# Kernel tuning notes

Measured on AMD Instinct MI355X. Metric: run time of the kernel, lower is better.

Reference implementation:

```python
"""Two-layer hybrid decoder trunk (interleaved + parallel token mixers).

Layer 0 (even): macaron half-SwiGLU -> [multi-scale causal pooling mixer || chunked causal
spatial-gating mixer] as parallel head groups of one combined projection -> half-SwiGLU.
Layer 1 (odd):  macaron half-SwiGLU -> S5 complex-diagonal MIMO SSM (associative scan) + GLU
-> half-SwiGLU.
Every sub-layer: RMSNorm -> adaLN shift/scale from c -> f -> RMSNorm -> gated residual add.

Inputs:  x (BATCH, SEQ, D_MODEL) float32, c (BATCH, D_MODEL) float32, plus weights.
Output:  (BATCH, SEQ, D_MODEL).
"""
import math
import jax, jax.numpy as jnp
from jax import lax

D_MODEL = 1024
BATCH = 8
SEQ = 2048
DEPTH = 2

F32 = jnp.float32
EPS = 1e-6
N_SUB = 3
D_FF = ((8 * D_MODEL // 3 + 127) // 128) * 128
FFN_RES_WEIGHT = 0.5
D_MIX = D_MODEL
POOL_WINDOWS = (2, 4, 8, 16)
N_POOL = len(POOL_WINDOWS)
POOL_WIDTH = D_MIX // 2
POOL_GD = POOL_WIDTH // N_POOL
SGU_WIDTH = D_MIX // 2
SGU_HEADS = 4
SGU_HD = SGU_WIDTH // SGU_HEADS
CHUNK = 128
SSM_WIDTH = D_MIX
SSM_GROUP = 16
SSM_GROUPS = SSM_WIDTH // SSM_GROUP
SSM_STATE = 64
DT_MIN = 1e-3
DT_MAX = 1e-1
N_EVEN = (DEPTH + 1) // 2
N_ODD = DEPTH // 2


def rmsnorm(x, g):
    xf = x.astype(F32)
    y = xf * lax.rsqrt(jnp.mean(xf * xf, axis=-1, keepdims=True) + EPS)
    return (y * g.astype(F32)).astype(x.dtype)


def sublayer(x, fn, mod_k, g_pre, g_post, res_weight):
    shift, scale, gate = mod_k[:, 0, None, :], mod_k[:, 1, None, :], mod_k[:, 2, None, :]
    h = rmsnorm(x, g_pre) * (1.0 + scale) + shift
    y = rmsnorm(fn(h), g_post)
    return x + res_weight * gate * y


def swiglu(h, w_in, w_out):
    a, b = jnp.split(h @ w_in, 2, axis=-1)
    return (jax.nn.silu(a) * b) @ w_out


def pool_mixer(a, w_group, ch_scale):
    s_len = a.shape[1]
    cs = jnp.cumsum(a.astype(F32), axis=1)
    pos = jnp.arange(1, s_len + 1, dtype=F32)[None, :, None]
    diffs = []
    for g, w in enumerate(POOL_WINDOWS):
        sl = slice(g * POOL_GD, (g + 1) * POOL_GD)
        c_g = cs[..., sl]
        lagged = jnp.pad(c_g, ((0, 0), (w, 0), (0, 0)))[:, :s_len]
        mean = (c_g - lagged) / jnp.minimum(pos, float(w))
        diffs.append(mean - a[..., sl].astype(F32))
    d = jnp.stack(diffs, axis=2).astype(a.dtype)
    y = jnp.einsum('bsgi,gio->bsgo', d, w_group)
    return y.reshape(a.shape) * ch_scale


def sgu_mixer(z, ln_g, ln_b, w_s, b_s):
    u, v = jnp.split(z, 2, axis=-1)
    bsz, s_len, _ = u.shape
    vf = v.astype(F32).reshape(bsz, s_len, SGU_HEADS, SGU_HD)
    mu = jnp.mean(vf, axis=-1, keepdims=True)
    var = jnp.mean(jnp.square(vf - mu), axis=-1, keepdims=True)
    vn = ((vf - mu) * lax.rsqrt(var + EPS)).reshape(bsz, s_len, SGU_WIDTH) * ln_g + ln_b
    vn = vn.astype(u.dtype).reshape(bsz, s_len // CHUNK, CHUNK, SGU_HEADS, SGU_HD)
    causal = jnp.tril(jnp.ones((CHUNK, CHUNK), dtype=bool))
    w = jnp.where(causal[None], w_s, 0.0)
    s = jnp.einsum('hts,bcshd->bcthd', w, vn) + b_s.T[None, None, :, :, None]
    return u * s.reshape(bsz, s_len, SGU_WIDTH)


def s5_mixer(u, lam_re, lam_im, b_re, b_im, c_re, c_im, d_skip, log_dt, w_glu):
    bsz, s_len, _ = u.shape
    lam = lax.complex(lam_re.astype(F32), lam_im.astype(F32))
    dt = jnp.exp(log_dt.astype(F32))[:, None]
    lam_bar = jnp.exp(lam * dt)
    bmat = lax.complex(b_re.astype(F32), b_im.astype(F32))
    b_bar = ((lam_bar - 1.0) / lam)[..., None] * bmat
    cmat = lax.complex(c_re.astype(F32), c_im.astype(F32))
    uf = u.astype(F32)
    ug = uf.reshape(bsz, s_len, SSM_GROUPS, SSM_GROUP).astype(jnp.complex64)
    bu = jnp.einsum('gpn,bsgn->bsgp', b_bar, ug)
    a_seq = jnp.broadcast_to(lam_bar, (1, s_len) + lam_bar.shape)

    def combine(left, right):
        a_l, x_l = left
        a_r, x_r = right
        return a_r * a_l, a_r * x_l + x_r

    _, states = lax.associative_scan(combine, (a_seq, bu), axis=1)
    y = jnp.einsum('gnp,bsgp->bsgn', cmat, states).real.reshape(bsz, s_len, SSM_WIDTH)
    y = y + d_skip.astype(F32) * uf
    g = jax.nn.gelu(y).astype(u.dtype)
    a, b = jnp.split(g @ w_glu, 2, axis=-1)
    return a * jax.nn.sigmoid(b)


def setup_inputs(seed: int = 0) -> dict:
    key = jax.random.key(seed)
    ks = iter(jax.random.split(key, 32))

    def nrm(shape, scale):
        return jax.random.normal(next(ks), shape, F32) * scale

    D = D_MODEL
    x = nrm((BATCH, SEQ, D), 1.0)
    c = nrm((BATCH, D), 1.0)
    ada_w = nrm((DEPTH, D, N_SUB * 3 * D), 0.5 * D ** -0.5)
    ada_b = nrm((DEPTH, N_SUB * 3 * D), 0.02)
    norm_pre = 1.0 + nrm((DEPTH, N_SUB, D), 0.02)
    norm_post = 1.0 + nrm((DEPTH, N_SUB, D), 0.02)
    ffn_w_in = nrm((DEPTH, 2, D, 2 * D_FF), D ** -0.5)
    ffn_w_out = nrm((DEPTH, 2, D_FF, D), D_FF ** -0.5)
    ab_w_in = nrm((N_EVEN, D, POOL_WIDTH + 2 * SGU_WIDTH), D ** -0.5)
    pool_w = nrm((N_EVEN, N_POOL, POOL_GD, POOL_GD), POOL_GD ** -0.5)
    pool_scale = 1.0 + nrm((N_EVEN, POOL_WIDTH), 0.1)
    sgu_ln_g = 1.0 + nrm((N_EVEN, SGU_WIDTH), 0.02)
    sgu_ln_b = nrm((N_EVEN, SGU_WIDTH), 0.02)
    sgu_w = nrm((N_EVEN, SGU_HEADS, CHUNK, CHUNK), 0.5 * CHUNK ** -0.5)
    sgu_b = 1.0 + nrm((N_EVEN, SGU_HEADS, CHUNK), 0.02)
    ab_w_out = nrm((N_EVEN, POOL_WIDTH + SGU_WIDTH, D), (POOL_WIDTH + SGU_WIDTH) ** -0.5)
    ssm_w_in = nrm((N_ODD, D, SSM_WIDTH), D ** -0.5)
    n_idx = jnp.arange(SSM_STATE, dtype=F32)
    ssm_lam_re = -0.5 + nrm((N_ODD, SSM_GROUPS, SSM_STATE), 0.01)
    ssm_lam_im = jnp.pi * n_idx + nrm((N_ODD, SSM_GROUPS, SSM_STATE), 0.01)
    ssm_b_re = nrm((N_ODD, SSM_GROUPS, SSM_STATE, SSM_GROUP), (2 * SSM_GROUP) ** -0.5)
    ssm_b_im = nrm((N_ODD, SSM_GROUPS, SSM_STATE, SSM_GROUP), (2 * SSM_GROUP) ** -0.5)
    ssm_c_re = nrm((N_ODD, SSM_GROUPS, SSM_GROUP, SSM_STATE), SSM_STATE ** -0.5)
    ssm_c_im = nrm((N_ODD, SSM_GROUPS, SSM_GROUP, SSM_STATE), SSM_STATE ** -0.5)
    ssm_d = nrm((N_ODD, SSM_WIDTH), 1.0)
    ssm_log_dt = jax.random.uniform(next(ks), (N_ODD, SSM_GROUPS), F32,
                                    math.log(DT_MIN), math.log(DT_MAX))
    ssm_w_glu = nrm((N_ODD, SSM_WIDTH, 2 * D), SSM_WIDTH ** -0.5)
    return {'x': x, 'c': c, 'ada_w': ada_w, 'ada_b': ada_b,
            'norm_pre': norm_pre, 'norm_post': norm_post,
            'ffn_w_in': ffn_w_in, 'ffn_w_out': ffn_w_out,
            'ab_w_in': ab_w_in, 'pool_w': pool_w, 'pool_scale': pool_scale,
            'sgu_ln_g': sgu_ln_g, 'sgu_ln_b': sgu_ln_b, 'sgu_w': sgu_w, 'sgu_b': sgu_b,
            'ab_w_out': ab_w_out, 'ssm_w_in': ssm_w_in,
            'ssm_lam_re': ssm_lam_re, 'ssm_lam_im': ssm_lam_im,
            'ssm_b_re': ssm_b_re, 'ssm_b_im': ssm_b_im,
            'ssm_c_re': ssm_c_re, 'ssm_c_im': ssm_c_im,
            'ssm_d': ssm_d, 'ssm_log_dt': ssm_log_dt, 'ssm_w_glu': ssm_w_glu}


def reference(x, c, ada_w, ada_b, norm_pre, norm_post, ffn_w_in, ffn_w_out,
              ab_w_in, pool_w, pool_scale, sgu_ln_g, sgu_ln_b, sgu_w, sgu_b, ab_w_out,
              ssm_w_in, ssm_lam_re, ssm_lam_im, ssm_b_re, ssm_b_im, ssm_c_re, ssm_c_im,
              ssm_d, ssm_log_dt, ssm_w_glu):
    cond = jax.nn.silu(c)
    for l in range(DEPTH):
        mod = (cond @ ada_w[l] + ada_b[l]).reshape(-1, N_SUB, 3, D_MODEL)
        i = l // 2

        x = sublayer(x, lambda h: swiglu(h, ffn_w_in[l, 0], ffn_w_out[l, 0]),
                     mod[:, 0], norm_pre[l, 0], norm_post[l, 0], FFN_RES_WEIGHT)

        if l % 2 == 0:
            def mix(h):
                z = h @ ab_w_in[i]
                y_a = pool_mixer(z[..., :POOL_WIDTH], pool_w[i], pool_scale[i])
                y_b = sgu_mixer(jax.nn.gelu(z[..., POOL_WIDTH:]), sgu_ln_g[i], sgu_ln_b[i],
                                sgu_w[i], sgu_b[i])
                return jnp.concatenate([y_a, y_b], axis=-1) @ ab_w_out[i]
        else:
            def mix(h):
                return s5_mixer(h @ ssm_w_in[i], ssm_lam_re[i], ssm_lam_im[i],
                                ssm_b_re[i], ssm_b_im[i], ssm_c_re[i], ssm_c_im[i],
                                ssm_d[i], ssm_log_dt[i], ssm_w_glu[i])
        x = sublayer(x, mix, mod[:, 1], norm_pre[l, 1], norm_post[l, 1], 1.0)

        x = sublayer(x, lambda h: swiglu(h, ffn_w_in[l, 1], ffn_w_out[l, 1]),
                     mod[:, 2], norm_pre[l, 2], norm_post[l, 2], FFN_RES_WEIGHT)
    return x
```

## Files before the change

kernel.hip:

```cpp
#include <hip/hip_runtime.h>
#include <hip/hip_cooperative_groups.h>
#include <cstdio>
#include <cstdint>
namespace cg = cooperative_groups;
namespace pg8 {
#define PG8_LAS __attribute__((address_space(3)))
typedef unsigned short bf16_t;
typedef short bf16x8 __attribute__((ext_vector_type(8)));
typedef float f32x4 __attribute__((ext_vector_type(4)));
typedef unsigned u32x4 __attribute__((ext_vector_type(4)));
constexpr int BM = 256, BK = 64, HALF = 128, HTB = HALF * BK * 2  , STAGE_BYTES = 8 * HTB, NXCD = 8, WGM = 8;

__host__ __device__ __forceinline__ int lds_byte(int r, int c) { const int st = (r >> 4) * 2 + (c >> 5), rr = r & 15, cc = c & 31, ob = rr * 64 + cc * 2; return st * 1024 + (ob ^ (((ob >> 9) & 1) << 5)); }
__host__ __device__ __forceinline__ void stage_rc(int b, int& R, int& C) { const int st = b / 1024, sb = b % 1024, swz = sb ^ (((sb >> 9) & 1) << 5); R = (st >> 1) * 16 + swz / 64; C = (st & 1) * 32 + (swz % 64) / 2; }
__host__ __device__ __forceinline__ int perm32(int rho) { const int n = rho >> 4, i = rho & 15; return 8 * (i >> 2) + 4 * n + (i & 3); }

struct Unit { int pm, pn; };
struct Gemm { const bf16_t* A; const bf16_t* Bt; int M, N, K; };

struct StaticOrder {
    int nM, nN, nwg, G, c;
    __host__ __device__ void init(int M, int N, int G_, int c_) { nM = M / BM; nN = N / BM; nwg = nM * nN; G = G_; c = c_; }
    __host__ __device__ bool next(int i, Unit& u) const {
        const long L = (long)i * G + c; if (L >= nwg) return false;
// ... 191 lines not shown
        } else {
            XB_SPIN(xb_ld(&bar[XB_XGEN(b.x)]) == gen, bar);
            __builtin_amdgcn_fence(__ATOMIC_ACQUIRE, "agent");
            asm volatile("s_waitcnt vmcnt(0)" ::: "memory");
        }
    }
    __syncthreads();
}


#ifndef MK_PER_PHASE
#define MK_PER_PHASE 0
#endif
#define PROBE_MASK 0u
#define PROBE_N 0
#define PROBE_SYNC 0

constexpr int T_ = 16384, D_ = 1024, DFF = 2816, SEQ = 2048;
constexpr float EPS = 1e-6f;
constexpr size_t MiB = 1u << 20;
constexpr size_t WS_MOD = 0, WS_BAR = 768 * 1024, WS_LAML = 1 * MiB, WS_MW = 2 * MiB, WS_V = 14 * MiB, WS_WIN = 18 * MiB, WS_WOUT = 62 * MiB, WS_ABIN = 84 * MiB,
                 WS_ABOUT = 87 * MiB, WS_SSMIN = 89 * MiB, WS_GLU = 91 * MiB, WS_SMALL = 95 * MiB, WS_H = 96 * MiB, WS_F = 128 * MiB, WS_ACT = 160 * MiB,
                 WS_END = 248 * MiB;
constexpr size_t WS_Z = WS_ACT, WS_YCAT = WS_ACT + 48 * MiB;
constexpr size_t WS_U = WS_ACT, WS_YI = WS_ACT + 32 * MiB, WS_XS = WS_ACT + 64 * MiB, WS_G = WS_H, WS_SST = WS_F;
constexpr int LDS_BYTES = 135168;
constexpr int NPH = 24;

struct Args { const float* in[26]; float* out; unsigned char* ws; int ph_lo, ph_hi; };

__device__ __forceinline__ float wave_sum(float v) {
#pragma unroll
    for (int o = 1; o < 64; o <<= 1) v += __shfl_xor(v, o);
    return v;
}
__device__ __forceinline__ float bf2f(unsigned b) { return __uint_as_float(b << 16); }
__device__ __forceinline__ unsigned f2bf(float f) { unsigned u = __float_as_uint(f); return (u + 0x7fffu + ((u >> 16) & 1u)) >> 16; }
__device__ __forceinline__ f32x4 ld4bf(const bf16_t* p) { const u32x2 v = *(const u32x2*)p; f32x4 r; r.x = __uint_as_float(v.x << 16); r.y = __uint_as_float(v.x & 0xffff0000u); r.z = __uint_as_float(v.y << 16); r.w = __uint_as_float(v.y & 0xffff0000u); return r; }
__device__ __forceinline__ void st4bf(bf16_t* p, f32x4 v) { u32x2 w; w.x = cvt_pk_bf16(v.x, v.y); w.y = cvt_pk_bf16(v.z, v.w); *(u32x2*)p = w; }
__device__ __forceinline__ float gelu_tanh(float x) { const float t = 1.5957691216f * (x + 0.044715f * x * x * x); return x * __builtin_amdgcn_rcpf(1.0f + __expf(-t)); }

template <int MODE> struct EpiGated {
    static constexpr bool PERM = true, AFTER_DRAIN = false;
    bf16_t* O; int ldc;
    __device__ __forceinline__ void operator()(const f32x4 (&acc)[2][2][4][2], const pg8::Unit& u, int wr, int wc, int fr, int fq) const {
        const int row0 = u.pm * 256 + wr * 64 + fr, col0 = u.pn * 128 + wc * 32 + 8 * fq;
#pragma unroll
        for (int ai = 0; ai < 2; ++ai)
#pragma unroll
            for (int m = 0; m < 4; ++m) {
                bf16_t* rowp = O + (size_t)(row0 + ai * 128 + m * 16) * ldc + col0;
                float v[8];
#pragma unroll
                for (int n = 0; n < 2; ++n)
#pragma unroll
                    for (int i = 0; i < 4; ++i) { const float a = acc[ai][0][m][n][i], b = acc[ai][1][m][n][i];
                        v[n * 4 + i] = (MODE == 0) ? a * b * __builtin_amdgcn_rcpf(1.0f + __expf(-a)) : a * __builtin_amdgcn_rcpf(1.0f + __expf(-b)); }
                u32x4 w; w.x = cvt_pk_bf16(v[0], v[1]); w.y = cvt_pk_bf16(v[2], v[3]); w.z = cvt_pk_bf16(v[4], v[5]); w.w = cvt_pk_bf16(v[6], v[7]);
                *(u32x4*)rowp = w;
            }
    }
};
struct EpiPlain {
    static constexpr bool PERM = true, AFTER_DRAIN = false;
    bf16_t* O; int ldc; int gelu_from;
    __device__ __forceinline__ void operator()(const f32x4 (&acc)[2][2][4][2], const pg8::Unit& u, int wr, int wc, int fr, int fq) const {
        const int row0 = u.pm * 256 + wr * 64 + fr, col0 = u.pn * 256 + wc * 32 + 8 * fq; const bool gl = u.pn >= gelu_from;
#pragma unroll
        for (int ai = 0; ai < 2; ++ai)
#pragma unroll
            for (int m = 0; m < 4; ++m) {
                bf16_t* rowp = O + (size_t)(row0 + ai * 128 + m * 16) * ldc + col0;
#pragma unroll
                for (int bj = 0; bj < 2; ++bj) { f32x4 v0 = acc[ai][bj][m][0], v1 = acc[ai][bj][m][1];
                    if (gl) {
#pragma unroll
                        for (int i = 0; i < 4; ++i) { v0[i] = gelu_tanh(v0[i]); v1[i] = gelu_tanh(v1[i]); } }
                    u32x4 w; w.x = cvt_pk_bf16(v0[0], v0[1]); w.y = cvt_pk_bf16(v0[2], v0[3]); w.z = cvt_pk_bf16(v1[0], v1[1]); w.w = cvt_pk_bf16(v1[2], v1[3]);
                    *(u32x4*)(rowp + bj * 128) = w; }
            }
    }
};

__device__ __forceinline__ void transpose_item(const float* W, int K, int N, bf16_t* WT, int mode, LAS float* scr, int item, int lane) {
    const int nblk = N / 32, kb = item / nblk, nb = item % nblk, k0 = 64 * kb, n0 = 32 * nb;
    int r0 = n0;
    if (mode) { const int half = N >> 1, hf = (n0 >= half) ? 1 : 0, j = n0 - hf * half; r0 = (j >> 7) * 256 + hf * 128 + (j & 127); }
#pragma unroll 8
    for (int i = 0; i < 32; ++i) { const int kk = 2 * i + (lane >> 5); scr[kk * 33 + (lane & 31)] = W[(size_t)(k0 + kk) * N + n0 + (lane & 31)]; }
    asm volatile("s_waitcnt lgkmcnt(0)" ::: "memory");
    const int c = lane & 7;
#pragma unroll
    for (int j = 0; j < 4; ++j) { const int n = (lane >> 3) + 8 * j; const LAS float* s = scr + (8 * c) * 33 + n;
        u32x4 o; o.x = cvt_pk_bf16(s[0 * 33], s[1 * 33]); o.y = cvt_pk_bf16(s[2 * 33], s[3 * 33]); o.z = cvt_pk_bf16(s[4 * 33], s[5 * 33]); o.w = cvt_pk_bf16(s[6 * 33], s[7 * 33]);
        *(u32x4*)(WT + (size_t)(r0 + n) * K + k0 + 8 * c) = o; }
    asm volatile("s_waitcnt lgkmcnt(0)" ::: "memory");
}

__device__ __forceinline__ void ssm_precompute(const int tidv, int g, const float* lam_re, const float* lam_im, const float* b_re, const float* b_im, const float* c_re, const float* c_im,
                                               const float* log_dt, bf16_t* MW, bf16_t* V, float* lamL, LAS unsigned char* L) {
    LAS float* pw = (LAS float*)L;
    LAS float* Bb = pw + 17 * 64 * 2;
    LAS float* Cc = Bb + 2048;
    LAS float* Kk = Cc + 2048;
    const int tid = tidv;
    const float dt = expf(log_dt[g]);
    for (int idx = tid; idx < 17 * 64; idx += 512) { const int j = idx >> 6, p = idx & 63; const float lr = lam_re[g * 64 + p], li = lam_im[g * 64 + p];
        const float mag = expf((float)j * dt * lr); double rev = (double)j * (double)dt * (double)li * 0.15915494309189535; rev -= rint(rev);
        const float ang = (float)(rev * 6.283185307179586); pw[idx * 2] = mag * __cosf(ang); pw[idx * 2 + 1] = mag * __sinf(ang); }
    for (int idx = tid; idx < 1024; idx += 512) { const int p = idx >> 4; const float lr = lam_re[g * 64 + p], li = lam_im[g * 64 + p];
        const float mag = expf(dt * lr); double rev = (double)dt * (double)li * 0.15915494309189535; rev -= rint(rev); const float ang = (float)(rev * 6.283185307179586);
        const float er = mag * __cosf(ang) - 1.0f, ei = mag * __sinf(ang);
        const float den = 1.0f / (lr * lr + li * li); const float qr = (er * lr + ei * li) * den, qi = (ei * lr - er * li) * den;
        const float br = b_re[g * 1024 + idx], bi = b_im[g * 1024 + idx];
        Bb[idx * 2] = qr * br - qi * bi; Bb[idx * 2 + 1] = qr * bi + qi * br; }
    for (int idx = tid; idx < 1024; idx += 512) { Cc[idx * 2] = c_re[g * 1024 + idx]; Cc[idx * 2 + 1] = c_im[g * 1024 + idx]; }
    __syncthreads();
    for (int idx = tid; idx < 4096; idx += 512) { const int j = idx >> 8, n = (idx >> 4) & 15, m = idx & 15; float s = 0.f;
        for (int p = 0; p < 64; ++p) { const float cr = Cc[(n * 64 + p) * 2], ci = Cc[(n * 64 + p) * 2 + 1], pr = pw[(j * 64 + p) * 2], pi = pw[(j * 64 + p) * 2 + 1];
            const float xr = cr * pr - ci * pi, xi = cr * pi + ci * pr; s += xr * Bb[(p * 16 + m) * 2] - xi * Bb[(p * 16 + m) * 2 + 1]; }
        Kk[idx] = s; }
    __syncthreads();
    bf16_t* MWg = MW + (size_t)g * 384 * 256; bf16_t* Vg = V + (size_t)g * 256 * 128;
    for (int q = tid; q < 32768; q += 512) { const int row = q >> 7, c2 = (q & 127) * 2; const int t = row >> 4, n = row & 15, s = c2 >> 4, m = c2 & 15;
        float v0 = 0.f, v1 = 0.f; if (s <= t) { v0 = Kk[((t - s) * 16 + n) * 16 + m]; v1 = Kk[((t - s) * 16 + n) * 16 + m + 1]; }
        *(unsigned*)(MWg + row * 256 + c2) = cvt_pk_bf16(v0, v1); }
    for (int q = tid; q < 16384; q += 512) { const int r = q >> 7, c2 = (q & 127) * 2; const int p = r >> 1, ri = r & 1, s = c2 >> 4, m = c2 & 15;
        const float pr = pw[((15 - s) * 64 + p) * 2], pi = pw[((15 - s) * 64 + p) * 2 + 1]; float v[2];
#pragma unroll
        for (int e = 0; e < 2; ++e) { const float br = Bb[(p * 16 + m + e) * 2], bi = Bb[(p * 16 + m + e) * 2 + 1]; v[e] = ri ? (pr * bi + pi * br) : (pr * br - pi * bi); }
        *(unsigned*)(MWg + (256 + r) * 256 + c2) = cvt_pk_bf16(v[0], v[1]); }
    for (int q = tid; q < 16384; q += 512) { const int row = q >> 6, p = q & 63; const int t = row >> 4, n = row & 15;
        const float cr = Cc[(n * 64 + p) * 2], ci = Cc[(n * 64 + p) * 2 + 1], pr = pw[((t + 1) * 64 + p) * 2], pi = pw[((t + 1) * 64 + p) * 2 + 1];
        *(unsigned*)(Vg + row * 128 + 2 * p) = cvt_pk_bf16(cr * pr - ci * pi, -(cr * pi + ci * pr)); }
    if (tid < 64) { lamL[(g * 64 + tid) * 2] = pw[(16 * 64 + tid) * 2]; lamL[(g * 64 + tid) * 2 + 1] = pw[(16 * 64 + tid) * 2 + 1]; }
}

__device__ __forceinline__ void p0_phase(const int tidv, const Args& a, LAS unsigned char* L, const bool do_mod) {
    const int tid = tidv, lane = tid & 63, wave = __builtin_amdgcn_readfirstlane(tid >> 6), G = gridDim.x, bx = blockIdx.x;
    unsigned char* ws = a.ws;
    for (int g = bx; g < 64; g += G) {
        ssm_precompute(tidv, g, a.in[17], a.in[18], a.in[19], a.in[20], a.in[21], a.in[22], a.in[24], (bf16_t*)(ws + WS_MW), (bf16_t*)(ws + WS_V), (float*)(ws + WS_LAML), L);
        __syncthreads(); }
    { bf16_t* pwt = (bf16_t*)(ws + WS_SMALL); bf16_t* sgw = pwt + 65536; const float* pool_w = a.in[9]; const float* sgu_w = a.in[13];
      for (int i = bx * 512 + tid; i < 65536; i += G * 512) { const int gg = i >> 14, o = (i >> 7) & 127, ii = i & 127;
          pwt[i] = (bf16_t)f2bf(pool_w[(gg * 128 + ii) * 128 + o]); sgw[i] = (ii <= o) ? (bf16_t)f2bf(sgu_w[i]) : (bf16_t)0; } }
    { LAS float* cond = (LAS float*)L; const float* c = a.in[1];
      for (int i = tid; i < 8192; i += 512) { const float v = c[i]; cond[i] = v / (1.0f + __expf(-v)); }
      __syncthreads();
      float* mod = (float*)(ws + WS_MOD); const float* ada_w = a.in[2]; const float* ada_b = a.in[3];
      if (do_mod) for (int it = bx; it < 1152; it += G) { const int l = it / 576, r = it % 576, jc = r >> 5, kc = r & 31; const int j = jc * 512 + tid;
          float acc[8];
#pragma unroll
          for (int b = 0; b < 8; ++b) acc[b] = 0.f;
          const float* wp = ada_w + ((size_t)l * 1024 + kc * 32) * 9216 + j;
#pragma unroll 8
          for (int kk = 0; kk < 32; ++kk) { const float w = wp[(size_t)kk * 9216];
#pragma unroll
              for (int b = 0; b < 8; ++b) acc[b] += cond[b * 1024 + kc * 32 + kk] * w; }
          const float bias = (kc == 0) ? ada_b[l * 9216 + j] : 0.f;
#pragma unroll
          for (int b = 0; b < 8; ++b) atomicAdd(mod + ((size_t)l * 8 + b) * 9216 + j, acc[b] + bias); }
      __syncthreads(); }
    { LAS float* scr = (LAS float*)(L + wave * 8448); const int gw = bx * 8 + wave, NGW = G * 8;
      constexpr int I_IN = 16 * 176, I_OUT = 44 * 32, I_ABIN = 16 * 48, I_SQ = 16 * 32, I_GLU = 16 * 64;
      constexpr int NIT = 4 * I_IN + 4 * I_OUT + I_ABIN + 2 * I_SQ + I_GLU;
      for (int it = gw; it < NIT; it += NGW) { int r = it;
          if (r < 4 * I_IN) { const int w = r / I_IN; transpose_item(a.in[6] + (size_t)w * 1024 * 5632, 1024, 5632, (bf16_t*)(ws + WS_WIN) + (size_t)w * 5632 * 1024, 1, scr, r % I_IN, lane); continue; } r -= 4 * I_IN;
          if (r < 4 * I_OUT) { const int w = r / I_OUT; transpose_item(a.in[7] + (size_t)w * 2816 * 1024, 2816, 1024, (bf16_t*)(ws + WS_WOUT) + (size_t)w * 1024 * 2816, 0, scr, r % I_OUT, lane); continue; } r -= 4 * I_OUT;
          if (r < I_ABIN) { transpose_item(a.in[8], 1024, 1536, (bf16_t*)(ws + WS_ABIN), 0, scr, r, lane); continue; } r -= I_ABIN;
          if (r < I_SQ) { transpose_item(a.in[15], 1024, 1024, (bf16_t*)(ws + WS_ABOUT), 0, scr, r, lane); continue; } r -= I_SQ;
          if (r < I_SQ) { transpose_item(a.in[16], 1024, 1024, (bf16_t*)(ws + WS_SSMIN), 0, scr, r, lane); continue; } r -= I_SQ;
          transpose_item(a.in[25], 1024, 2048, (bf16_t*)(ws + WS_GLU), 1, scr, r, lane); } }
}

template <bool HAS_PREV, bool HAS_NEXT>
__device__ __forceinline__ void r_phase(const int tidv, const float* xin, const bf16_t* f, float* xout, bf16_t* h, const float* gpost, const float* modprev, float rw, const float* gpre, const float* modnext) {
    const int tid = tidv, lane = tid & 63, wave = tid >> 6; const int gw = blockIdx.x * 8 + wave, NGW = gridDim.x * 8;
    for (int rb = gw; rb < T_ / 8; rb += NGW) {
        const int r0 = rb * 8, b = r0 / SEQ;
        f32x4 A1[4], A2[4], A3[4];
#pragma unroll
        for (int c = 0; c < 4; ++c) { const int col = c * 256 + lane * 4;
            if (HAS_PREV) { const f32x4 gp = *(const f32x4*)(gpost + col), gt = *(const f32x4*)(modprev + (size_t)b * 9216 + 2048 + col); A1[c] = gp * gt * rw; }
            if (HAS_NEXT) { const f32x4 gq = *(const f32x4*)(gpre + col), sc = *(const f32x4*)(modnext + (size_t)b * 9216 + 1024 + col); A2[c] = gq * (sc + 1.0f); A3[c] = *(const f32x4*)(modnext + (size_t)b * 9216 + col); } }
        for (int r = r0; r < r0 + 8; ++r) {
            f32x4 xv[4];
#pragma unroll
            for (int c = 0; c < 4; ++c) xv[c] = *(const f32x4*)(xin + (size_t)r * D_ + c * 256 + lane * 4);
            if (HAS_PREV) { f32x4 fv[4]; float ss = 0.f;
#pragma unroll
                for (int c = 0; c < 4; ++c) { fv[c] = ld4bf(f + (size_t)r * D_ + c * 256 + lane * 4); ss += fv[c].x * fv[c].x + fv[c].y * fv[c].y + fv[c].z * fv[c].z + fv[c].w * fv[c].w; }
                const float rs = rsqrtf(wave_sum(ss) * (1.0f / D_) + EPS);
#pragma unroll
                for (int c = 0; c < 4; ++c) { xv[c] = xv[c] + A1[c] * fv[c] * rs; *(f32x4*)(xout + (size_t)r * D_ + c * 256 + lane * 4) = xv[c]; } }
            if (HAS_NEXT) { float ss = 0.f;
#pragma unroll
                for (int c = 0; c < 4; ++c) ss += xv[c].x * xv[c].x + xv[c].y * xv[c].y + xv[c].z * xv[c].z + xv[c].w * xv[c].w;
                const float rs = rsqrtf(wave_sum(ss) * (1.0f / D_) + EPS);
#pragma unroll
                for (int c = 0; c < 4; ++c) st4bf(h + (size_t)r * D_ + c * 256 + lane * 4, xv[c] * rs * A2[c] + A3[c]); }
        }
    }
}

__device__ __forceinline__ void mix0_phase(const int tidv, const bf16_t* z, const bf16_t* pool_wt, const float* pool_scale, const float* ln_g, const float* ln_b, const bf16_t* sguw, const float* sgu_b,
                                           bf16_t* ycat, LAS unsigned char* L) {
    LAS unsigned char* As = L; LAS unsigned char* Bs = L + 34816; LAS float* st = (LAS float*)(L + 69632);
    const int tid = tidv, lane = tid & 63, wave = __builtin_amdgcn_readfirstlane(tid >> 6), fr = lane & 15, fq = lane >> 4;
    for (int it = blockIdx.x; it < 1024; it += gridDim.x) {
        const int q = it >> 3, unit = it & 7, row0 = q * 128;
        __syncthreads();
        if (unit < 4) {
            const int g = unit, w = 2 << g, i4 = tid & 31, t0 = (tid >> 5) * 8, pos0 = (q & 15) * 128 + t0;
            const bf16_t* zp = z + (size_t)(row0 + t0) * 1536 + g * 128 + 4 * i4;
            f32x4 sum = {0.f, 0.f, 0.f, 0.f};
            for (int k = 1; k < w; ++k) if (pos0 - k >= 0) sum = sum + ld4bf(zp - (ptrdiff_t)k * 1536);
#pragma unroll
            for (int r = 0; r < 8; ++r) { const int pos = pos0 + r; const f32x4 cur = ld4bf(zp + (ptrdiff_t)r * 1536); sum = sum + cur;
                if (r > 0 && pos - w >= 0) sum = sum - ld4bf(zp + (ptrdiff_t)(r - w) * 1536);
                const float inv = 1.0f / (float)min(pos + 1, w); const f32x4 d = sum * inv - cur;
                u32x2 o; o.x = cvt_pk_bf16(d.x, d.y); o.y = cvt_pk_bf16(d.z, d.w); *(LAS u32x2*)(As + (t0 + r) * 272 + 8 * i4) = o; }
#pragma unroll
            for (int e = 0; e < 4; ++e) { const int idx = tid + e * 512, r = idx >> 4, c = idx & 15; *(LAS u32x4*)(Bs + r * 272 + c * 16) = *(const u32x4*)(pool_wt + g * 16384 + r * 128 + c * 8); }
        } else {
            const int hh = unit - 4;
#pragma unroll
            for (int e = 0; e < 4; ++e) { const int idx = tid + e * 512, r = idx >> 4, c = idx & 15; *(LAS u32x4*)(As + r * 272 + c * 16) = *(const u32x4*)(sguw + hh * 16384 + r * 128 + c * 8); }
            for (int i = 0; i < 16; ++i) { const int s = wave * 16 + i; const unsigned vv = *(const unsigned*)(z + (size_t)(row0 + s) * 1536 + 1024 + hh * 128 + 2 * lane);
                const float v0 = __uint_as_float(vv << 16), v1 = __uint_as_float(vv & 0xffff0000u); const float mean = wave_sum(v0 + v1) * (1.0f / 128.0f);
                const float d0 = v0 - mean, d1 = v1 - mean; const float var = wave_sum(d0 * d0 + d1 * d1) * (1.0f / 128.0f);
                if (lane == 0) { st[s * 2] = mean; st[s * 2 + 1] = rsqrtf(var + EPS); } }
            __syncthreads();
            const int d = tid & 127, sg = tid >> 7; const float gln = ln_g[hh * 128 + d], bln = ln_b[hh * 128 + d];
#pragma unroll
            for (int sb = 0; sb < 4; ++sb) { const int s0 = sg * 32 + sb * 8; float vn[8];
#pragma unroll
                for (int k = 0; k < 8; ++k) { const float v = bf2f(z[(size_t)(row0 + s0 + k) * 1536 + 1024 + hh * 128 + d]); vn[k] = (v - st[(s0 + k) * 2]) * st[(s0 + k) * 2 + 1] * gln + bln; }
                u32x4 o; o.x = cvt_pk_bf16(vn[0], vn[1]); o.y = cvt_pk_bf16(vn[2], vn[3]); o.z = cvt_pk_bf16(vn[4], vn[5]); o.w = cvt_pk_bf16(vn[6], vn[7]);
                *(LAS u32x4*)(Bs + d * 272 + s0 * 2) = o; }
        }
        __syncthreads();
        const int wr = wave >> 1, wc = wave & 1;
        f32x4 acc[2][4];
#pragma unroll
        for (int m = 0; m < 2; ++m)
#pragma unroll
            for (int n = 0; n < 4; ++n) acc[m][n] = (f32x4){0.f, 0.f, 0.f, 0.f};
#pragma unroll
        for (int kk = 0; kk < 4; ++kk) { bf16x8 Af[2];
#pragma unroll
            for (int m = 0; m < 2; ++m) Af[m] = *(const LAS bf16x8*)(As + (32 * wr + 16 * m + fr) * 272 + kk * 64 + fq * 16);
#pragma unroll
            for (int n = 0; n < 4; ++n) { const bf16x8 Bf = *(const LAS bf16x8*)(Bs + (64 * wc + 16 * n + fr) * 272 + kk * 64 + fq * 16);
#pragma unroll
                for (int m = 0; m < 2; ++m) acc[m][n] = __builtin_amdgcn_mfma_f32_16x16x32_bf16(Bf, Af[m], acc[m][n], 0, 0, 0); } }
#pragma unroll
        for (int m = 0; m < 2; ++m) { const int row = 32 * wr + 16 * m + fr;
#pragma unroll
            for (int n = 0; n < 4; ++n) { const int col = 64 * wc + 16 * n + 4 * fq;
                if (unit < 4) { const f32x4 sc = *(const f32x4*)(pool_scale + unit * 128 + col); st4bf(ycat + (size_t)(row0 + row) * 1024 + unit * 128 + col, acc[m][n] * sc); }
                else { const int hh = unit - 4; const f32x4 uu = ld4bf(z + (size_t)(row0 + row) * 1536 + 512 + hh * 128 + col); const float bs = sgu_b[hh * 128 + row];
                    st4bf(ycat + (size_t)(row0 + row) * 1024 + 512 + hh * 128 + col, uu * (acc[m][n] + bs)); } } }
    }
}

__device__ __forceinline__ void s1_phase(const int tidv, const bf16_t* u, const bf16_t* MW, bf16_t* yintra, float* Sst, LAS unsigned char* L) {
    const int tid = tidv, lane = tid & 63, wave = __builtin_amdgcn_readfirstlane(tid >> 6), fr = lane & 15, fq = lane >> 4;
    for (int it = blockIdx.x; it < 256; it += gridDim.x) {
        const int g = it >> 2, cb = it & 3, colw = cb * 256 + wave * 32;
        bf16x8 Bf[2][8];
#pragma unroll
        for (int nt = 0; nt < 2; ++nt)
#pragma unroll
            for (int kk = 0; kk < 8; ++kk) { const int col = colw + nt * 16 + fr; Bf[nt][kk] = *(const bf16x8*)(u + ((size_t)col * 16 + 2 * kk + (fq >> 1)) * 1024 + g * 16 + (fq & 1) * 8); }
        for (int rb = 0; rb < 3; ++rb) {
            __syncthreads();
#pragma unroll
            for (int e = 0; e < 8; ++e) { const int idx = tid + e * 512, r = idx >> 5, c = idx & 31; *(LAS u32x4*)(L + r * 528 + c * 16) = *(const u32x4*)(MW + ((size_t)g * 384 + rb * 128 + r) * 256 + c * 8); }
            __syncthreads();
            f32x4 acc[8][2];
#pragma unroll
            for (int mt = 0; mt < 8; ++mt) { acc[mt][0] = (f32x4){0.f, 0.f, 0.f, 0.f}; acc[mt][1] = (f32x4){0.f, 0.f, 0.f, 0.f}; }
#pragma unroll
            for (int mt = 0; mt < 8; ++mt)
#pragma unroll
                for (int kk = 0; kk < 8; ++kk) { const bf16x8 Af = *(const LAS bf16x8*)(L + (mt * 16 + fr) * 528 + kk * 64 + fq * 16);
                    acc[mt][0] = __builtin_amdgcn_mfma_f32_16x16x32_bf16(Af, Bf[0][kk], acc[mt][0], 0, 0, 0);
                    acc[mt][1] = __builtin_amdgcn_mfma_f32_16x16x32_bf16(Af, Bf[1][kk], acc[mt][1], 0, 0, 0); }
#pragma unroll
            for (int mt = 0; mt < 8; ++mt)
#pragma unroll
                for (int nt = 0; nt < 2; ++nt) { const int col = colw + nt * 16 + fr;
                    if (rb < 2) { const int t = rb * 8 + mt; st4bf(yintra + ((size_t)col * 16 + t) * 1024 + g * 16 + fq * 4, acc[mt][nt]); }
                    else *(f32x4*)(Sst + ((size_t)col * 64 + g) * 128 + mt * 16 + fq * 4) = acc[mt][nt]; }
        }
    }
}
__device__ __forceinline__ void s2_phase(const int tidv, const float* Sst, const float* lamL, bf16_t* Xs) {
    for (int gt = blockIdx.x * 512 + tidv; gt < 32768; gt += gridDim.x * 512) {
        const int b = gt >> 12, gp = gt & 4095; const float lr = lamL[gp * 2], li = lamL[gp * 2 + 1]; float xr = 0.f, xi = 0.f;
#pragma unroll 8
        for (int c = 0; c < 128; ++c) { const size_t idx = ((size_t)(b * 128 + c) * 4096 + gp) * 2; *(unsigned*)(Xs + idx) = cvt_pk_bf16(xr, xi);
            const f32x2 s = *(const f32x2*)(Sst + idx); const float nr = lr * xr - li * xi + s.x, ni = lr * xi + li * xr + s.y; xr = nr; xi = ni; }
    }
}
__device__ __forceinline__ void s3_phase(const int tidv, const bf16_t* Xs, const bf16_t* V, const bf16_t* yintra, const bf16_t* u, const float* dskip, bf16_t* gout, LAS unsigned char* L) {
    const int tid = tidv, lane = tid & 63, wave = __builtin_amdgcn_readfirstlane(tid >> 6), fr = lane & 15, fq = lane >> 4;
    for (int it = blockIdx.x; it < 256; it += gridDim.x) {
        const int g = it >> 2, cb = it & 3, colw = cb * 256 + wave * 32;
        bf16x8 Bf[2][4];
#pragma unroll
        for (int nt = 0; nt < 2; ++nt)
#pragma unroll
            for (int kk = 0; kk < 4; ++kk) { const int col = colw + nt * 16 + fr; Bf[nt][kk] = *(const bf16x8*)(Xs + ((size_t)col * 64 + g) * 128 + kk * 32 + fq * 8); }
        __syncthreads();
#pragma unroll
        for (int e = 0; e < 8; ++e) { const int idx = tid + e * 512, r = idx >> 4, c = idx & 15; *(LAS u32x4*)(L + r * 272 + c * 16) = *(const u32x4*)(V + ((size_t)g * 256 + r) * 128 + c * 8); }
        __syncthreads();
        const f32x4 ds = *(const f32x4*)(dskip + g * 16 + fq * 4);
        for (int hf = 0; hf < 2; ++hf) {
            f32x4 acc[8][2];
#pragma unroll
            for (int mt = 0; mt < 8; ++mt) { acc[mt][0] = (f32x4){0.f, 0.f, 0.f, 0.f}; acc[mt][1] = (f32x4){0.f, 0.f, 0.f, 0.f}; }
#pragma unroll
            for (int mt = 0; mt < 8; ++mt)
#pragma unroll
                for (int kk = 0; kk < 4; ++kk) { const bf16x8 Af = *(const LAS bf16x8*)(L + ((hf * 8 + mt) * 16 + fr) * 272 + kk * 64 + fq * 16);
                    acc[mt][0] = __builtin_amdgcn_mfma_f32_16x16x32_bf16(Af, Bf[0][kk], acc[mt][0], 0, 0, 0);
                    acc[mt][1] = __builtin_amdgcn_mfma_f32_16x16x32_bf16(Af, Bf[1][kk], acc[mt][1], 0, 0, 0); }
#pragma unroll
            for (int mt = 0; mt < 8; ++mt)
#pragma unroll
                for (int nt = 0; nt < 2; ++nt) { const int col = colw + nt * 16 + fr, t = hf * 8 + mt; const size_t o = ((size_t)col * 16 + t) * 1024 + g * 16 + fq * 4;
                    const f32x4 y = acc[mt][nt] + ld4bf(yintra + o) + ds * ld4bf(u + o); f32x4 r;
#pragma unroll
                    for (int i = 0; i < 4; ++i) r[i] = gelu_tanh(y[i]);
                    st4bf(gout + o, r); }
        }
    }
}

__global__ void __launch_bounds__(512, 2) mega(Args a) {
    extern __shared__ __attribute__((aligned(16))) unsigned char lds_raw[];
    LAS unsigned char* L = (LAS unsigned char*)lds_raw;
    cg::grid_group grid = cg::this_grid();
    volatile LAS unsigned* stw = (volatile LAS unsigned*)(L + 131072);
    if (threadIdx.x < 2) stw[threadIdx.x] = 0u;
    __syncthreads();
    const XcdBarrier xbar = xcd_barrier_post((unsigned*)(a.ws + WS_BAR), stw);
    unsigned char* ws = a.ws;
    const float* x_in = a.in[0]; float* out = a.out;
    const float* norm_pre = a.in[4]; const float* norm_post = a.in[5];
    const float* mod = (const float*)(ws + WS_MOD);
    bf16_t* H = (bf16_t*)(ws + WS_H); bf16_t* F = (bf16_t*)(ws + WS_F); bf16_t* ACT = (bf16_t*)(ws + WS_ACT);
    const int G = gridDim.x, bx = blockIdx.x;
#define MODP(l, s) (mod + (size_t)(l) * 8 * 9216 + (s) * 3072)
#define NPRE(l, s) (norm_pre + ((l) * 3 + (s)) * 1024)
#define NPOST(l, s) (norm_post + ((l) * 3 + (s)) * 1024)
    for (int ph = a.ph_lo; ph < a.ph_hi; ++ph) {
        int nrep = 1; if ((PROBE_MASK >> ph) & 1u) nrep += PROBE_N;
        for (int rep = 0; rep < nrep; ++rep) {
        int tidv = threadIdx.x; asm volatile("" : "+v"(tidv));
        switch (ph) {
        case 0: p0_phase(tidv, a, L, rep == 0); break;
        case 1: r_phase<false, true>(tidv, x_in, nullptr, nullptr, H, nullptr, nullptr, 0.f, NPRE(0, 0), MODP(0, 0)); break;
        case 4: r_phase<true, true>(tidv, x_in, F, out, H, NPOST(0, 0), MODP(0, 0), 0.5f, NPRE(0, 1), MODP(0, 1)); break;
        case 8: case 11: case 14: case 20: {
            int lp, sp, ln, sn; float rw;
            if (ph == 8) { lp = 0; sp = 1; ln = 0; sn = 2; rw = 1.0f; } else if (ph == 11) { lp = 0; sp = 2; ln = 1; sn = 0; rw = 0.5f; }
            else if (ph == 14) { lp = 1; sp = 0; ln = 1; sn = 1; rw = 0.5f; } else { lp = 1; sp = 1; ln = 1; sn = 2; rw = 1.0f; }
            r_phase<true, true>(tidv, out, F, out, H, NPOST(lp, sp), MODP(lp, sp), rw, NPRE(ln, sn), MODP(ln, sn)); } break;
        case 23: r_phase<true, false>(tidv, out, F, out, nullptr, NPOST(1, 2), MODP(1, 2), 0.5f, nullptr, nullptr); break;
        case 2: case 9: case 12: case 21: {
            const int w = (ph == 2) ? 0 : (ph == 9) ? 1 : (ph == 12) ? 2 : 3;
            pg8::Gemm g{H, (const bf16_t*)(ws + WS_WIN) + (size_t)w * 5632 * 1024, T_, 2 * DFF, D_}; pg8::StaticOrder S; S.init(T_, 2 * DFF, G, bx);
            EpiGated<0> E{ACT, DFF}; pg8::gemm_phase<EpiGated<0>, pg8::StaticOrder, true, true>(L, g, S, E, tidv); } break;
        case 3: case 10: case 13: case 22: case 5: case 7: case 15: {
            pg8::Gemm g; EpiPlain E;
            if (ph == 5) { g = pg8::Gemm{H, (const bf16_t*)(ws + WS_ABIN), T_, 1536, D_}; E = EpiPlain{(bf16_t*)(ws + WS_Z), 1536, 2}; }
            else if (ph == 7) { g = pg8::Gemm{(const bf16_t*)(ws + WS_YCAT), (const bf16_t*)(ws + WS_ABOUT), T_, D_, D_}; E = EpiPlain{F, D_, 1 << 30}; }
            else if (ph == 15) { g = pg8::Gemm{H, (const bf16_t*)(ws + WS_SSMIN), T_, D_, D_}; E = EpiPlain{(bf16_t*)(ws + WS_U), D_, 1 << 30}; }
            else { const int w = (ph == 3) ? 0 : (ph == 10) ? 1 : (ph == 13) ? 2 : 3;
                g = pg8::Gemm{ACT, (const bf16_t*)(ws + WS_WOUT) + (size_t)w * 1024 * 2816, T_, D_, DFF}; E = EpiPlain{F, D_, 1 << 30}; }
            pg8::StaticOrder S; S.init(g.M, g.N, G, bx);
            pg8::gemm_phase<EpiPlain, pg8::StaticOrder, true, true>(L, g, S, E, tidv); } break;
        case 6: mix0_phase(tidv, (const bf16_t*)(ws + WS_Z), (const bf16_t*)(ws + WS_SMALL), a.in[10], a.in[11], a.in[12], (const bf16_t*)(ws + WS_SMALL) + 65536, a.in[14], (bf16_t*)(ws + WS_YCAT), L); break;
        case 16: s1_phase(tidv, (const bf16_t*)(ws + WS_U), (const bf16_t*)(ws + WS_MW), (bf16_t*)(ws + WS_YI), (float*)(ws + WS_SST), L); break;
        case 17: s2_phase(tidv, (const float*)(ws + WS_SST), (const float*)(ws + WS_LAML), (bf16_t*)(ws + WS_XS)); break;
        case 18: s3_phase(tidv, (const bf16_t*)(ws + WS_XS), (const bf16_t*)(ws + WS_V), (const bf16_t*)(ws + WS_YI), (const bf16_t*)(ws + WS_U), a.in[23], (bf16_t*)(ws + WS_G), L); break;
        case 19: { pg8::Gemm g{(const bf16_t*)(ws + WS_G), (const bf16_t*)(ws + WS_GLU), T_, 2 * D_, D_}; pg8::StaticOrder S; S.init(T_, 2 * D_, G, bx);
            EpiGated<1> E{F, D_}; pg8::gemm_phase<EpiGated<1>, pg8::StaticOrder, true, true>(L, g, S, E, tidv); } break;
        default: break;
        }
        }
        if (ph + 1 < a.ph_hi) { if (ph == 0) grid.sync(); else xcd_barrier(xbar); for (int s = 0; s < PROBE_SYNC; ++s) xcd_barrier(xbar); }
    }
}

extern "C" void kernel_launch(void* const* d_in, const int* in_sizes, int n_in, void* d_out, int out_size, void* d_ws, size_t ws_size, hipStream_t stream) {
    static int grid = 0;
    if (grid == 0) {
        if (n_in != 26 || in_sizes[0] != T_ * D_ || out_size != T_ * D_ || ws_size < WS_END) { fprintf(stderr, "kernel_launch: unexpected shapes (n_in %d, in0 %d, out %d, ws %zu)\n", n_in, n_in > 0 ? in_sizes[0] : -1, out_size, ws_size); grid = -1; return; }
        int dev = 0, cus = 0, per_cu = 0;
        if (hipGetDevice(&dev) != hipSuccess || hipDeviceGetAttribute(&cus, hipDeviceAttributeMultiprocessorCount, dev) != hipSuccess) { grid = -1; return; }
        if (hipFuncSetAttribute((const void*)mega, hipFuncAttributeMaxDynamicSharedMemorySize, LDS_BYTES) != hipSuccess) { fprintf(stderr, "kernel_launch: hipFuncSetAttribute failed\n"); grid = -1; return; }
        if (hipOccupancyMaxActiveBlocksPerMultiprocessor(&per_cu, (const void*)mega, 512, LDS_BYTES) != hipSuccess || per_cu < 1) { fprintf(stderr, "kernel_launch: occupancy query gave %d\n", per_cu); per_cu = 1; (void)hipGetLastError(); }
        grid = cus * per_cu;
    }
    if (grid < 0) return;
    (void)hipMemsetAsync((char*)d_ws, 0, 1 * MiB, stream);
    Args a{};
    for (int i = 0; i < 26; ++i) a.in[i] = (const float*)d_in[i];
    a.out = (float*)d_out; a.ws = (unsigned char*)d_ws;
#if MK_PER_PHASE
    for (int ph = 0; ph < NPH; ++ph) { a.ph_lo = ph; a.ph_hi = ph + 1; hipLaunchKernelGGL(mega, dim3(grid), dim3(512), LDS_BYTES, stream, a); }
#else
    a.ph_lo = 0; a.ph_hi = NPH;
    void* args[] = {&a};
    hipError_t e = hipLaunchCooperativeKernel((const void*)mega, dim3(grid), dim3(512), args, LDS_BYTES, stream);
    if (e != hipSuccess) fprintf(stderr, "kernel_launch: cooperative launch failed: %s (grid %d)\n", hipGetErrorString(e), grid);
#endif
}
```

Measured before the change: 1.751 ms.

## Restructure prologue transposes, adaLN GEMV, pool prep, and S5 scan loads

The weight transpose loop now decodes items up front and software-pipelines the global loads of the next tile into registers while the current tile goes through LDS. The adaLN modulation GEMV is rebuilt to use vectorized f32x4 weight loads with a k-split reduction in LDS, replacing the per-element atomicAdds. Pool-mixer prep is templated on window size so all window rows are loaded into registers at once, the SGU row loads are batched, and the S2 scan batches its state loads using fewer threads. The grid.sync after phase 0 becomes an XCD barrier, with a conditional grid.sync added at entry. Together these aim to cut latency-bound global access and atomic traffic, at the cost of more register pressure and a weaker barrier after phase 0.

```diff
diff --git a/kernel.hip b/kernel.hip
--- a/kernel.hip
+++ b/kernel.hip
@@ -297,21 +297,21 @@
     }
 };
 
-__device__ __forceinline__ void transpose_item(const float* W, int K, int N, bf16_t* WT, int mode, LAS float* scr, int item, int lane) {
-    const int nblk = N / 32, kb = item / nblk, nb = item % nblk, k0 = 64 * kb, n0 = 32 * nb;
+struct TItem { const float* src; bf16_t* dst; int N, K; };
+__device__ __forceinline__ TItem t_decode(const Args& a, unsigned char* ws, int r) {
+    constexpr int I_IN = 16 * 176, I_OUT = 44 * 32, I_ABIN = 16 * 48, I_SQ = 16 * 32;
+    const float* W; bf16_t* WT; int K, N, mode = 0;
+    if (r < 4 * I_IN) { const int w = r / I_IN; r -= w * I_IN; W = a.in[6] + (size_t)w * 1024 * 5632; K = 1024; N = 5632; WT = (bf16_t*)(ws + WS_WIN) + (size_t)w * 5632 * 1024; mode = 1; }
+    else if ((r -= 4 * I_IN) < 4 * I_OUT) { const int w = r / I_OUT; r -= w * I_OUT; W = a.in[7] + (size_t)w * 2816 * 1024; K = 2816; N = 1024; WT = (bf16_t*)(ws + WS_WOUT) + (size_t)w * 1024 * 2816; }
+    else if ((r -= 4 * I_OUT) < I_ABIN) { W = a.in[8]; K = 1024; N = 1536; WT = (bf16_t*)(ws + WS_ABIN); }
+    else if ((r -= I_ABIN) < I_SQ) { W = a.in[15]; K = 1024; N = 1024; WT = (bf16_t*)(ws + WS_ABOUT); }
+    else if ((r -= I_SQ) < I_SQ) { W = a.in[16]; K = 1024; N = 1024; WT = (bf16_t*)(ws + WS_SSMIN); }
+    else { r -= I_SQ; W = a.in[25]; K = 1024; N = 2048; WT = (bf16_t*)(ws + WS_GLU); mode = 1; }
+    const int nblk = N / 32, kb = r / nblk, nb = r % nblk, k0 = 64 * kb, n0 = 32 * nb;
     int r0 = n0;
     if (mode) { const int half = N >> 1, hf = (n0 >= half) ? 1 : 0, j = n0 - hf * half; r0 = (j >> 7) * 256 + hf * 128 + (j & 127); }
-#pragma unroll 8
-    for (int i = 0; i < 32; ++i) { const int kk = 2 * i + (lane >> 5); scr[kk * 33 + (lane & 31)] = W[(size_t)(k0 + kk) * N + n0 + (lane & 31)]; }
-    asm volatile("s_waitcnt lgkmcnt(0)" ::: "memory");
-    const int c = lane & 7;
-#pragma unroll
-    for (int j = 0; j < 4; ++j) { const int n = (lane >> 3) + 8 * j; const LAS float* s = scr + (8 * c) * 33 + n;
-        u32x4 o; o.x = cvt_pk_bf16(s[0 * 33], s[1 * 33]); o.y = cvt_pk_bf16(s[2 * 33], s[3 * 33]); o.z = cvt_pk_bf16(s[4 * 33], s[5 * 33]); o.w = cvt_pk_bf16(s[6 * 33], s[7 * 33]);
-        *(u32x4*)(WT + (size_t)(r0 + n) * K + k0 + 8 * c) = o; }
-    asm volatile("s_waitcnt lgkmcnt(0)" ::: "memory");
-}
-
+    TItem t; t.src = W + (size_t)k0 * N + n0; t.dst = WT + (size_t)r0 * K + k0; t.N = N; t.K = K; return t;
+}
 __device__ __forceinline__ void ssm_precompute(const int tidv, int g, const float* lam_re, const float* lam_im, const float* b_re, const float* b_im, const float* c_re, const float* c_im,
                                                const float* log_dt, bf16_t* MW, bf16_t* V, float* lamL, LAS unsigned char* L) {
     LAS float* pw = (LAS float*)L;
@@ -364,29 +364,46 @@
       for (int i = tid; i < 8192; i += 512) { const float v = c[i]; cond[i] = v / (1.0f + __expf(-v)); }
       __syncthreads();
       float* mod = (float*)(ws + WS_MOD); const float* ada_w = a.in[2]; const float* ada_b = a.in[3];
-      if (do_mod) for (int it = bx; it < 1152; it += G) { const int l = it / 576, r = it % 576, jc = r >> 5, kc = r & 31; const int j = jc * 512 + tid;
-          float acc[8];
-#pragma unroll
-          for (int b = 0; b < 8; ++b) acc[b] = 0.f;
-          const float* wp = ada_w + ((size_t)l * 1024 + kc * 32) * 9216 + j;
-#pragma unroll 8
-          for (int kk = 0; kk < 32; ++kk) { const float w = wp[(size_t)kk * 9216];
-#pragma unroll
-              for (int b = 0; b < 8; ++b) acc[b] += cond[b * 1024 + kc * 32 + kk] * w; }
-          const float bias = (kc == 0) ? ada_b[l * 9216 + j] : 0.f;
-#pragma unroll
-          for (int b = 0; b < 8; ++b) atomicAdd(mod + ((size_t)l * 8 + b) * 9216 + j, acc[b] + bias); }
+      LAS float* red = cond + 8192;
+      if (do_mod) for (int it = bx; it < 256; it += G) { const int l = it >> 7, col0 = (it & 127) * 72, c4 = tid % 18, ks = tid / 18;
+          f32x4 acc[8];
+#pragma unroll
+          for (int b = 0; b < 8; ++b) acc[b] = (f32x4){0.f, 0.f, 0.f, 0.f};
+          if (ks < 28) {
+              const float* wp = ada_w + (size_t)l * 1024 * 9216 + col0 + 4 * c4;
+#pragma unroll 4
+              for (int k = ks; k < 1024; k += 28) { const f32x4 w = *(const f32x4*)(wp + (size_t)k * 9216);
+#pragma unroll
+                  for (int b = 0; b < 8; ++b) acc[b] = acc[b] + w * cond[b * 1024 + k]; }
+#pragma unroll
+              for (int b = 0; b < 8; ++b) *(LAS f32x4*)(red + (ks * 8 + b) * 72 + 4 * c4) = acc[b]; }
+          __syncthreads();
+          for (int o = tid; o < 576; o += 512) { const int b = o / 72, cc = o % 72; float s = ada_b[l * 9216 + col0 + cc];
+              for (int k2 = 0; k2 < 28; ++k2) s += red[(k2 * 8 + b) * 72 + cc];
+              mod[((size_t)l * 8 + b) * 9216 + col0 + cc] = s; }
+          __syncthreads(); }
       __syncthreads(); }
     { LAS float* scr = (LAS float*)(L + wave * 8448); const int gw = bx * 8 + wave, NGW = G * 8;
-      constexpr int I_IN = 16 * 176, I_OUT = 44 * 32, I_ABIN = 16 * 48, I_SQ = 16 * 32, I_GLU = 16 * 64;
-      constexpr int NIT = 4 * I_IN + 4 * I_OUT + I_ABIN + 2 * I_SQ + I_GLU;
-      for (int it = gw; it < NIT; it += NGW) { int r = it;
-          if (r < 4 * I_IN) { const int w = r / I_IN; transpose_item(a.in[6] + (size_t)w * 1024 * 5632, 1024, 5632, (bf16_t*)(ws + WS_WIN) + (size_t)w * 5632 * 1024, 1, scr, r % I_IN, lane); continue; } r -= 4 * I_IN;
-          if (r < 4 * I_OUT) { const int w = r / I_OUT; transpose_item(a.in[7] + (size_t)w * 2816 * 1024, 2816, 1024, (bf16_t*)(ws + WS_WOUT) + (size_t)w * 1024 * 2816, 0, scr, r % I_OUT, lane); continue; } r -= 4 * I_OUT;
-          if (r < I_ABIN) { transpose_item(a.in[8], 1024, 1536, (bf16_t*)(ws + WS_ABIN), 0, scr, r, lane); continue; } r -= I_ABIN;
-          if (r < I_SQ) { transpose_item(a.in[15], 1024, 1024, (bf16_t*)(ws + WS_ABOUT), 0, scr, r, lane); continue; } r -= I_SQ;
-          if (r < I_SQ) { transpose_item(a.in[16], 1024, 1024, (bf16_t*)(ws + WS_SSMIN), 0, scr, r, lane); continue; } r -= I_SQ;
-          transpose_item(a.in[25], 1024, 2048, (bf16_t*)(ws + WS_GLU), 1, scr, r, lane); } }
+      constexpr int NIT = 4 * 16 * 176 + 4 * 44 * 32 + 16 * 48 + 2 * 16 * 32 + 16 * 64;
+      int it = gw; TItem cur, nxt; float tv[32];
+      if (it < NIT) { cur = t_decode(a, ws, it);
+#pragma unroll
+          for (int i = 0; i < 32; ++i) tv[i] = cur.src[(size_t)(2 * i + (lane >> 5)) * cur.N + (lane & 31)]; }
+      while (it < NIT) {
+#pragma unroll
+          for (int i = 0; i < 32; ++i) scr[(2 * i + (lane >> 5)) * 33 + (lane & 31)] = tv[i];
+          const int itn = it + NGW;
+          if (itn < NIT) { nxt = t_decode(a, ws, itn);
+#pragma unroll
+              for (int i = 0; i < 32; ++i) tv[i] = nxt.src[(size_t)(2 * i + (lane >> 5)) * nxt.N + (lane & 31)]; }
+          asm volatile("s_waitcnt lgkmcnt(0)" ::: "memory");
+          const int cc = lane & 7;
+#pragma unroll
+          for (int j = 0; j < 4; ++j) { const int n = (lane >> 3) + 8 * j; const LAS float* s = scr + (8 * cc) * 33 + n;
+              u32x4 o; o.x = cvt_pk_bf16(s[0 * 33], s[1 * 33]); o.y = cvt_pk_bf16(s[2 * 33], s[3 * 33]); o.z = cvt_pk_bf16(s[4 * 33], s[5 * 33]); o.w = cvt_pk_bf16(s[6 * 33], s[7 * 33]);
+              *(u32x4*)(cur.dst + (size_t)n * cur.K + 8 * cc) = o; }
+          asm volatile("s_waitcnt lgkmcnt(0)" ::: "memory");
+          cur = nxt; it = itn; } }
 }
 
 template <bool HAS_PREV, bool HAS_NEXT>
@@ -419,6 +436,22 @@
     }
 }
 
+template <int W> __device__ __forceinline__ void pool_prep(const int tid, const int q, const bf16_t* z, const int row0, const int g, LAS unsigned char* As) {
+    const int i4 = tid & 31, t0 = (tid >> 5) * 8, pos0 = (q & 15) * 128 + t0;
+    const bf16_t* zp = z + (size_t)(row0 + t0) * 1536 + g * 128 + 4 * i4;
+    u32x2 raw[W + 7];
+#pragma unroll
+    for (int i = 0; i < W + 7; ++i) { const int rel = i - (W - 1); const bool valid = (pos0 + rel) >= 0; raw[i] = *(const u32x2*)(zp + (ptrdiff_t)(valid ? rel : 0) * 1536); if (!valid) { raw[i].x = 0u; raw[i].y = 0u; } }
+    f32x4 sum = {0.f, 0.f, 0.f, 0.f};
+#define UNPK(v) ((f32x4){__uint_as_float((v).x << 16), __uint_as_float((v).x & 0xffff0000u), __uint_as_float((v).y << 16), __uint_as_float((v).y & 0xffff0000u)})
+#pragma unroll
+    for (int i = 0; i < W - 1; ++i) sum = sum + UNPK(raw[i]);
+#pragma unroll
+    for (int r = 0; r < 8; ++r) { const f32x4 cur = UNPK(raw[W - 1 + r]); sum = sum + cur; if (r > 0) sum = sum - UNPK(raw[r - 1]);
+        const float inv = 1.0f / (float)min(pos0 + r + 1, W); const f32x4 d = sum * inv - cur;
+        u32x2 o; o.x = cvt_pk_bf16(d.x, d.y); o.y = cvt_pk_bf16(d.z, d.w); *(LAS u32x2*)(As + (t0 + r) * 272 + 8 * i4) = o; }
+#undef UNPK
+}
 __device__ __forceinline__ void mix0_phase(const int tidv, const bf16_t* z, const bf16_t* pool_wt, const float* pool_scale, const float* ln_g, const float* ln_b, const bf16_t* sguw, const float* sgu_b,
                                            bf16_t* ycat, LAS unsigned char* L) {
     LAS unsigned char* As = L; LAS unsigned char* Bs = L + 34816; LAS float* st = (LAS float*)(L + 69632);
@@ -427,22 +460,19 @@
         const int q = it >> 3, unit = it & 7, row0 = q * 128;
         __syncthreads();
         if (unit < 4) {
-            const int g = unit, w = 2 << g, i4 = tid & 31, t0 = (tid >> 5) * 8, pos0 = (q & 15) * 128 + t0;
-            const bf16_t* zp = z + (size_t)(row0 + t0) * 1536 + g * 128 + 4 * i4;
-            f32x4 sum = {0.f, 0.f, 0.f, 0.f};
-            for (int k = 1; k < w; ++k) if (pos0 - k >= 0) sum = sum + ld4bf(zp - (ptrdiff_t)k * 1536);
-#pragma unroll
-            for (int r = 0; r < 8; ++r) { const int pos = pos0 + r; const f32x4 cur = ld4bf(zp + (ptrdiff_t)r * 1536); sum = sum + cur;
-                if (r > 0 && pos - w >= 0) sum = sum - ld4bf(zp + (ptrdiff_t)(r - w) * 1536);
-                const float inv = 1.0f / (float)min(pos + 1, w); const f32x4 d = sum * inv - cur;
-                u32x2 o; o.x = cvt_pk_bf16(d.x, d.y); o.y = cvt_pk_bf16(d.z, d.w); *(LAS u32x2*)(As + (t0 + r) * 272 + 8 * i4) = o; }
+            const int g = unit;
+            if (g == 0) pool_prep<2>(tid, q, z, row0, g, As); else if (g == 1) pool_prep<4>(tid, q, z, row0, g, As); else if (g == 2) pool_prep<8>(tid, q, z, row0, g, As); else pool_prep<16>(tid, q, z, row0, g, As);
 #pragma unroll
             for (int e = 0; e < 4; ++e) { const int idx = tid + e * 512, r = idx >> 4, c = idx & 15; *(LAS u32x4*)(Bs + r * 272 + c * 16) = *(const u32x4*)(pool_wt + g * 16384 + r * 128 + c * 8); }
         } else {
             const int hh = unit - 4;
 #pragma unroll
             for (int e = 0; e < 4; ++e) { const int idx = tid + e * 512, r = idx >> 4, c = idx & 15; *(LAS u32x4*)(As + r * 272 + c * 16) = *(const u32x4*)(sguw + hh * 16384 + r * 128 + c * 8); }
-            for (int i = 0; i < 16; ++i) { const int s = wave * 16 + i; const unsigned vv = *(const unsigned*)(z + (size_t)(row0 + s) * 1536 + 1024 + hh * 128 + 2 * lane);
+            unsigned vraw[16];
+#pragma unroll
+            for (int i = 0; i < 16; ++i) vraw[i] = *(const unsigned*)(z + (size_t)(row0 + wave * 16 + i) * 1536 + 1024 + hh * 128 + 2 * lane);
+#pragma unroll
+            for (int i = 0; i < 16; ++i) { const int s = wave * 16 + i; const unsigned vv = vraw[i];
                 const float v0 = __uint_as_float(vv << 16), v1 = __uint_as_float(vv & 0xffff0000u); const float mean = wave_sum(v0 + v1) * (1.0f / 128.0f);
                 const float d0 = v0 - mean, d1 = v1 - mean; const float var = wave_sum(d0 * d0 + d1 * d1) * (1.0f / 128.0f);
                 if (lane == 0) { st[s * 2] = mean; st[s * 2 + 1] = rsqrtf(var + EPS); } }
@@ -513,11 +543,14 @@
     }
 }
 __device__ __forceinline__ void s2_phase(const int tidv, const float* Sst, const float* lamL, bf16_t* Xs) {
-    for (int gt = blockIdx.x * 512 + tidv; gt < 32768; gt += gridDim.x * 512) {
+    if (tidv < 128) for (int gt = blockIdx.x * 128 + tidv; gt < 32768; gt += gridDim.x * 128) {
         const int b = gt >> 12, gp = gt & 4095; const float lr = lamL[gp * 2], li = lamL[gp * 2 + 1]; float xr = 0.f, xi = 0.f;
-#pragma unroll 8
-        for (int c = 0; c < 128; ++c) { const size_t idx = ((size_t)(b * 128 + c) * 4096 + gp) * 2; *(unsigned*)(Xs + idx) = cvt_pk_bf16(xr, xi);
-            const f32x2 s = *(const f32x2*)(Sst + idx); const float nr = lr * xr - li * xi + s.x, ni = lr * xi + li * xr + s.y; xr = nr; xi = ni; }
+        for (int cb = 0; cb < 4; ++cb) { f32x2 sv[32];
+#pragma unroll
+            for (int c = 0; c < 32; ++c) sv[c] = *(const f32x2*)(Sst + ((size_t)(b * 128 + cb * 32 + c) * 4096 + gp) * 2);
+#pragma unroll
+            for (int c = 0; c < 32; ++c) { const size_t idx = ((size_t)(b * 128 + cb * 32 + c) * 4096 + gp) * 2; *(unsigned*)(Xs + idx) = cvt_pk_bf16(xr, xi);
+                const float nr = lr * xr - li * xi + sv[c].x, ni = lr * xi + li * xr + sv[c].y; xr = nr; xi = ni; } }
     }
 }
 __device__ __forceinline__ void s3_phase(const int tidv, const bf16_t* Xs, const bf16_t* V, const bf16_t* yintra, const bf16_t* u, const float* dskip, bf16_t* gout, LAS unsigned char* L) {
@@ -564,6 +597,7 @@
     if (threadIdx.x < 2) stw[threadIdx.x] = 0u;
     __syncthreads();
     const XcdBarrier xbar = xcd_barrier_post((unsigned*)(a.ws + WS_BAR), stw);
+    if (a.ph_lo > a.ph_hi) grid.sync();
     unsigned char* ws = a.ws;
     const float* x_in = a.in[0]; float* out = a.out;
     const float* norm_pre = a.in[4]; const float* norm_post = a.in[5];
@@ -609,7 +643,7 @@
         default: break;
         }
         }
-        if (ph + 1 < a.ph_hi) { if (ph == 0) grid.sync(); else xcd_barrier(xbar); for (int s = 0; s < PROBE_SYNC; ++s) xcd_barrier(xbar); }
+        if (ph + 1 < a.ph_hi) { xcd_barrier(xbar); for (int s = 0; s < PROBE_SYNC; ++s) xcd_barrier(xbar); }
     }
 }
 
```

Measured after the change: 1.722 ms. About the same (-1.6%).
